# Performance work log

Measured on AMD Instinct MI355X. Metric: run time of the kernel, lower is better.

## Reference

```python
import math
import jax, jax.numpy as jnp
from jax import lax
import numpy as np

D_MODEL = 1024
BATCH = 32
SEQ = 256
DEPTH = 2
DEC_BATCH = 4
DEC_SEQ = 4096

GRID_W = 64
CHUNK = 64
SUB = 16
EPS = 1e-6
D_FF = 2816
N_DIR = 2
N_BRANCH = 3
M_HEADS = 4
M_DK = 64
M_DV = 128
G_HEADS = 4
G_DK = 64
G_DV = 128
G_RANK = 16
G_TEMP = 16.0
H_HEADS = 4
H_DE = 64
H_DV = 128
MIX_W = 512

IN_SIZES = (
    M_HEADS * M_DK, M_HEADS * M_DK, M_HEADS * M_DV, M_HEADS * M_DV, N_DIR * 2 * M_HEADS,
    G_HEADS * G_DK, G_HEADS * G_DK, G_HEADS * G_DV, G_HEADS * G_DV, N_DIR * G_RANK,
    H_HEADS * H_DE, N_DIR * H_HEADS * H_DE, H_HEADS * H_DV, H_HEADS * H_DV,
    N_BRANCH * D_MODEL,
)
IN_COLS = sum(IN_SIZES)


def rmsnorm(x, w):
    x32 = x.astype(jnp.float32)
    y = x32 * lax.rsqrt(jnp.mean(x32 * x32, axis=-1, keepdims=True) + EPS)
    return y.astype(x.dtype) * w


def head_rmsnorm(x, w, n_heads):
    b, t, wd = x.shape
    xh = x.reshape(b, t, n_heads, wd // n_heads).astype(jnp.float32)
    xh = xh * lax.rsqrt(jnp.mean(xh * xh, axis=-1, keepdims=True) + EPS)
    return xh.reshape(b, t, wd) * w.astype(jnp.float32)


def to_heads(x, n_heads):
    b, t, _ = x.shape
    return x.reshape(b, t, n_heads, -1).transpose(0, 2, 1, 3)


def from_heads(x):
    b, h, t, d = x.shape
    return x.transpose(0, 2, 1, 3).reshape(b, t, h * d)


def dir_stack(fwd, bwd):
    return jnp.concatenate([fwd, jnp.flip(bwd, axis=2)], axis=1)


def dir_merge(o, n_heads):
    return o[:, :n_heads] + jnp.flip(o[:, n_heads:], axis=2)


def to_chunks(x):
    b, h, t = x.shape[:3]
    x = x.reshape(b, h, t // CHUNK, CHUNK, *x.shape[3:])
    return jnp.moveaxis(x, 2, 0)


def from_chunks(y):
    y = jnp.moveaxis(y, 0, 2)
    b, h, n, l = y.shape[:4]
    return y.reshape(b, h, n * l, *y.shape[4:])


def gated_linear_scan(q, k, v, log_a, s0):
    nb = CHUNK // SUB
    tri = jnp.tril(jnp.ones((SUB, SUB), bool))
    blk_lower = jnp.tril(jnp.ones((nb, nb), bool), -1)

    def step(s, inp):
        qc, kc, vc, la = inp
        b, h, l, dk = qc.shape
        dv = vc.shape[-1]
        g = jnp.cumsum(la, axis=2)
        o_inter = jnp.einsum('bhld,bhde->bhle', qc * jnp.exp(g), s)
        qs = qc.reshape(b, h, nb, SUB, dk)
        ks = kc.reshape(b, h, nb, SUB, dk)
        gs = g.reshape(b, h, nb, SUB, dk)
        vs = vc.reshape(b, h, nb, SUB, dv)
        g_end = gs[:, :, :, -1]
        q_off = qs[:, :, :, None] * jnp.exp(jnp.minimum(gs[:, :, :, None] - g_end[:, :, None, :, None], 0.0))
        k_off = ks * jnp.exp(g_end[:, :, :, None] - gs)
        a_off = jnp.einsum('bhijtd,bhjsd->bhijts', q_off, k_off) * blk_lower[:, :, None, None]
        o_off = jnp.einsum('bhijts,bhjse->bhite', a_off, vs)
        decay = jnp.exp(jnp.minimum(gs[:, :, :, :, None] - gs[:, :, :, None, :], 0.0))
        a_diag = jnp.einsum('bhntd,bhntsd,bhnsd->bhnts', qs, decay, ks) * tri
        o_diag = jnp.einsum('bhnts,bhnse->bhnte', a_diag, vs)
        o = o_inter + (o_off + o_diag).reshape(b, h, l, dv)
        g_last = g[:, :, -1]
        s_new = jnp.exp(g_last)[..., None] * s + jnp.einsum(
            'bhld,bhle->bhde', kc * jnp.exp(g_last[:, :, None] - g), vc)
        return s_new, o

    s_fin, o = lax.scan(step, s0, (to_chunks(q), to_chunks(k), to_chunks(v), to_chunks(log_a)))
    return from_chunks(o), s_fin


def mlstm_scan(q, k, v, log_i, log_f, c0, n0, m0):
    tri = jnp.tril(jnp.ones((CHUNK, CHUNK), bool))

    def step(carry, inp):
        c, n, m = carry
        qc, kc, vc, lic, lfc = inp
        b = jnp.cumsum(lfc, axis=-1)
        d = jnp.where(tri, b[..., :, None] - b[..., None, :] + lic[..., None, :], -jnp.inf)
        inter = b + m[..., None]
        m_t = jnp.maximum(inter, jnp.max(d, axis=-1))
        w = jnp.exp(d - m_t[..., None])
        sc = jnp.einsum('bhtd,bhsd->bhts', qc, kc) * w
        e_inter = jnp.exp(inter - m_t)
        num = jnp.einsum('bhts,bhse->bhte', sc, vc) + e_inter[..., None] * jnp.einsum('bhtd,bhde->bhte', qc, c)
        den = jnp.sum(sc, axis=-1) + e_inter * jnp.einsum('bhtd,bhd->bht', qc, n)
        h = num / jnp.maximum(jnp.abs(den), jnp.exp(-m_t))[..., None]
        b_last = b[..., -1]
        lw = b_last[..., None] - b + lic
        m_new = jnp.maximum(b_last + m, jnp.max(lw, axis=-1))
        ws = jnp.exp(lw - m_new[..., None])
        dec = jnp.exp(b_last + m - m_new)
        c_new = dec[..., None, None] * c + jnp.einsum('bhs,bhsd,bhse->bhde', ws, kc, vc)
        n_new = dec[..., None] * n + jnp.einsum('bhs,bhsd->bhd', ws, kc)
        return (c_new, n_new, m_new), h

    (c1, n1, m1), h = lax.scan(step, (c0, n0, m0), (to_chunks(q), to_chunks(k), to_chunks(v),
                                                  to_chunks(log_i), to_chunks(log_f)))
    return from_chunks(h), (c1, n1, m1)


def swiglu(h, w_in, w_out):
    gate, up = jnp.split(jnp.einsum('btd,df->btf', h, w_in), 2, axis=-1)
    return jnp.einsum('btf,fd->btd', jax.nn.silu(gate) * up, w_out)


def grid_position(n_tokens):
    rows = n_tokens // GRID_W
    quarter = D_MODEL // 4
    freqs = jnp.exp(-math.log(10000.0) * jnp.arange(quarter, dtype=jnp.float32) / quarter)
    r = jnp.arange(rows, dtype=jnp.float32)[:, None] * freqs
    cl = jnp.arange(GRID_W, dtype=jnp.float32)[:, None] * freqs
    r_emb = jnp.concatenate([jnp.sin(r), jnp.cos(r)], axis=-1)
    c_emb = jnp.concatenate([jnp.sin(cl), jnp.cos(cl)], axis=-1)
    emb = jnp.concatenate([jnp.broadcast_to(r_emb[:, None], (rows, GRID_W, D_MODEL // 2)),
                           jnp.broadcast_to(c_emb[None], (rows, GRID_W, D_MODEL // 2))], axis=-1)
    return emb.reshape(rows * GRID_W, D_MODEL)


def mixer(h, st, w_in, gate_bias_m, gla_w_up, gla_b, lb, head_norm, w_branch, w_out):
    f32 = jnp.float32
    b, t, _ = h.shape
    proj = jnp.einsum('btd,dc->btc', h, w_in).astype(f32)
    split_at = [int(s) for s in np.cumsum(IN_SIZES)[:-1]]
    (mq, mk, mv, mo, mif, gq, gk, gv, gr, glr, hq, hf, hv, hg, mg) = jnp.split(proj, split_at, axis=-1)
    c0, n0, m0, sg0, sh0 = [s.astype(f32) for s in st]

    q = to_heads(mq, M_HEADS) * (M_DK ** -0.5)
    k = to_heads(mk, M_HEADS)
    v = to_heads(mv, M_HEADS)
    gates = mif.reshape(b, t, N_DIR, 2, M_HEADS) + gate_bias_m.astype(f32)
    log_i = gates[:, :, :, 0].transpose(0, 2, 3, 1)
    log_f = jax.nn.log_sigmoid(gates[:, :, :, 1]).transpose(0, 2, 3, 1)
    h_m, (c1, n1, m1) = mlstm_scan(dir_stack(q, q), dir_stack(k, k), dir_stack(v, v),
                                   dir_stack(log_i[:, 0], log_i[:, 1]), dir_stack(log_f[:, 0], log_f[:, 1]),
                                   c0, n0, m0)
    y_m = jax.nn.sigmoid(mo) * head_rmsnorm(from_heads(dir_merge(h_m, M_HEADS)), head_norm[0], M_HEADS)

    q = to_heads(gq, G_HEADS) * (G_DK ** -0.5)
    k = to_heads(gk, G_HEADS)
    v = to_heads(gv, G_HEADS)
    la = jax.nn.log_sigmoid(jnp.einsum('btzr,zrc->btzc', glr.reshape(b, t, N_DIR, G_RANK), gla_w_up.astype(f32))
                            + gla_b.astype(f32)) / G_TEMP
    o_g, sg1 = gated_linear_scan(dir_stack(q, q), dir_stack(k, k), dir_stack(v, v),
                                 dir_stack(to_heads(la[:, :, 0], G_HEADS), to_heads(la[:, :, 1], G_HEADS)), sg0)
    y_g = jax.nn.silu(gr) * head_rmsnorm(from_heads(dir_merge(o_g, G_HEADS)), head_norm[1], G_HEADS)

    z = hf.reshape(b, t, N_DIR, H_HEADS * H_DE)
    lb = lb.astype(f32)
    log_fh = jnp.log(lb + (1.0 - lb) * jax.nn.sigmoid(z))
    key_h = (1.0 - lb) * jax.nn.sigmoid(-z)
    q = to_heads(hq, H_HEADS)
    i_v = to_heads(jax.nn.silu(hv), H_HEADS)
    o_h, sh1 = gated_linear_scan(dir_stack(q, q),
                                 dir_stack(to_heads(key_h[:, :, 0], H_HEADS), to_heads(key_h[:, :, 1], H_HEADS)),
                                 dir_stack(i_v, i_v),
                                 dir_stack(to_heads(log_fh[:, :, 0], H_HEADS), to_heads(log_fh[:, :, 1], H_HEADS)),
                                 sh0)
    y_h = jax.nn.silu(hg) * head_rmsnorm(from_heads(dir_merge(o_h, H_HEADS)), head_norm[2], H_HEADS)

    ys = jnp.stack([y_m, y_g, y_h], axis=2).astype(h.dtype)
    branch = jnp.einsum('btnc,ncd->btnd', ys, w_branch)
    merge_gate = jax.nn.sigmoid(mg).reshape(b, t, N_BRANCH, D_MODEL).astype(h.dtype)
    out = jnp.einsum('btd,de->bte', jnp.sum(merge_gate * branch, axis=2), w_out)
    return out.astype(h.dtype), (c1, n1, m1, sg1, sh1)


def trunk_layer(x, mod, pos, st, norm_pre, norm_post, w_ffn_in, w_ffn_out, w_in, gate_bias_m,
                gla_w_up, gla_b, lb, head_norm, w_branch, w_out):
    md = [mod[:, :, i] for i in range(9)]

    def modulate(x_, i, j):
        return rmsnorm(x_, norm_pre[j]) * (1.0 + md[i + 1]) + md[i]

    h = modulate(x, 0, 0)
    x = x + 0.5 * md[2] * rmsnorm(swiglu(h, w_ffn_in[0], w_ffn_out[0]), norm_post[0])
    h = modulate(x, 3, 1)
    if pos is not None:
        h = h + pos
    y, st = mixer(h, st, w_in, gate_bias_m, gla_w_up, gla_b, lb, head_norm, w_branch, w_out)
    x = x + md[5] * rmsnorm(y, norm_post[1])
    h = modulate(x, 6, 2)
    x = x + 0.5 * md[8] * rmsnorm(swiglu(h, w_ffn_in[1], w_ffn_out[1]), norm_post[2])
    return x, st


def setup_inputs(seed: int = 0) -> dict:
    key = jax.random.key(seed)
    ks = jax.random.split(key, 23)

    def nrm(k, shape, s):
        return jax.random.normal(k, shape, jnp.float32) * s

    gb = nrm(ks[16], (DEPTH, N_DIR, 2, M_HEADS), 1.0)
    mlstm_gate_bias = gb * jnp.array([0.1, 0.5], jnp.float32)[:, None] + jnp.array([0.0, 3.0], jnp.float32)[:, None]
    return {
        "x_prompt": nrm(ks[0], (BATCH, SEQ, D_MODEL), 1.0),
        "x_sample": nrm(ks[1], (DEC_BATCH, DEC_SEQ, D_MODEL), 1.0),
        "c": nrm(ks[2], (DEC_BATCH, D_MODEL), 1.0),
# ... rest of the reference not shown
```

## Files before the change

### kernel.hip

```cpp
#include <hip/hip_runtime.h>
#include <hip/hip_cooperative_groups.h>
#include <cstdio>
#include <cstdint>
namespace cg = cooperative_groups;

namespace pg8 {
#define PG8_LAS __attribute__((address_space(3)))
typedef unsigned short bf16_t;
typedef short bf16x8 __attribute__((ext_vector_type(8)));
typedef float f32x4 __attribute__((ext_vector_type(4)));
typedef unsigned u32x4 __attribute__((ext_vector_type(4)));
typedef unsigned u32x2 __attribute__((ext_vector_type(2)));
constexpr int BM = 256, BK = 64, HALF = 128, HTB = HALF * BK * 2, STAGE_BYTES = 8 * HTB, NXCD = 8, WGM = 8;

__host__ __device__ __forceinline__ int lds_byte(int r, int c) { const int st = (r >> 4) * 2 + (c >> 5), rr = r & 15, cc = c & 31, ob = rr * 64 + cc * 2; return st * 1024 + (ob ^ (((ob >> 9) & 1) << 5)); }
__host__ __device__ __forceinline__ void stage_rc(int b, int& R, int& C) { const int st = b / 1024, sb = b % 1024, swz = sb ^ (((sb >> 9) & 1) << 5); R = (st >> 1) * 16 + swz / 64; C = (st & 1) * 32 + (swz % 64) / 2; }
__host__ __device__ __forceinline__ int perm32(int rho) { const int n = rho >> 4, i = rho & 15; return 8 * (i >> 2) + 4 * n + (i & 3); }

struct Unit { int pm, pn; };
template <int M_, int N_, int K_, int LDA_, int LDB_> struct GemmT { const bf16_t* A; const bf16_t* Bt; static constexpr int M = M_, N = N_, K = K_, lda = LDA_, ldb = LDB_; };

template <int M_, int N_, int ADIV, int AMUL, int KS = 1> struct StaticOrderT {
    static constexpr int nM = M_ / BM, nN = N_ / BM, nwg = nM * nN;
    int G, c;
// ... 425 lines not shown

struct ItemInfo { int br, dir, head, seq, c, T, NC; };
__device__ __forceinline__ ItemInfo item_info(int g, int it) { ItemInfo I; const int hdb = it % 24, cgl = it / 24; I.br = hdb >> 3; I.dir = (hdb >> 2) & 1; I.head = hdb & 3;
    I.T = g < 2 ? 4096 : 256; I.NC = I.T >> 6; I.seq = cgl / I.NC; I.c = cgl % I.NC; return I; }
__device__ __forceinline__ int item_row(const ItemInfo& I, int s) { const int tau = I.c * 64 + s; return I.seq * I.T + (I.dir ? I.T - 1 - tau : tau); }
__device__ __forceinline__ float lb_of(const Args& a, int l, int ch) { if (l == 0) return 0.f; const float g0 = inp(a, I_HGAM)[ch], g1 = inp(a, I_HGAM)[256 + ch]; return 1.0f / (1.0f + expf(g0 - g1)); }

template <bool NEEDQ>
__device__ __forceinline__ void load_gated(const Args& a, const bf16_t* P, const ItemInfo& I, int l, int d, int sg, float (&qv)[8], float (&kv)[8], float (&la)[8]) {
    const int ch = I.head * 64 + d;
    if (I.br == 1) {
        float wup[16];
        const float* wp = inp(a, I_GWUP) + ((size_t)(l * 2 + I.dir) * 16) * 256 + ch;
#pragma unroll
        for (int r = 0; r < 16; ++r) wup[r] = wp[r * 256];
        const float gb = inp(a, I_GLB)[(l * 2 + I.dir) * 256 + ch];
#pragma unroll
        for (int i = 0; i < 8; ++i) { const bf16_t* pr = P + (size_t)item_row(I, 8 * sg + i) * PN;
            const u32x4 g0 = *(const u32x4*)(pr + C_GLR + I.dir * 16), g1 = *(const u32x4*)(pr + C_GLR + I.dir * 16 + 8);
            float z = gb;
            z += bflo(g0.x) * wup[0] + bfhi(g0.x) * wup[1] + bflo(g0.y) * wup[2] + bfhi(g0.y) * wup[3] + bflo(g0.z) * wup[4] + bfhi(g0.z) * wup[5] + bflo(g0.w) * wup[6] + bfhi(g0.w) * wup[7];
            z += bflo(g1.x) * wup[8] + bfhi(g1.x) * wup[9] + bflo(g1.y) * wup[10] + bfhi(g1.y) * wup[11] + bflo(g1.z) * wup[12] + bfhi(g1.z) * wup[13] + bflo(g1.w) * wup[14] + bfhi(g1.w) * wup[15];
            la[i] = logsigf_(z) * (1.0f / 16.0f);
            if (NEEDQ) qv[i] = bf2f(pr[C_GQ + ch]) * 0.125f; kv[i] = bf2f(pr[C_GK + ch]); }
    } else {
        const float lb = lb_of(a, l, ch);
#pragma unroll
        for (int i = 0; i < 8; ++i) { const bf16_t* pr = P + (size_t)item_row(I, 8 * sg + i) * PN;
            const float z = bf2f(pr[C_HF + I.dir * 256 + ch]); const float sg_ = sigmoidf_(z);
            la[i] = (lb == 0.f) ? logsigf_(z) : __logf(lb + (1.0f - lb) * sg_);
            if (NEEDQ) qv[i] = bf2f(pr[C_HQ + ch]) * 1.0f;
            kv[i] = (1.0f - lb) * (1.0f - sg_); }
    }
}
template <bool NEEDQ>
__device__ __forceinline__ void load_mlstm(const Args& a, const bf16_t* P, const ItemInfo& I, int l, int d, int sg, float (&qv)[8], float (&kv)[8], float (&lf)[8], float (&li)[8]) {
    const float bi = inp(a, I_GB)[((l * 2 + I.dir) * 2 + 0) * 4 + I.head], bf_ = inp(a, I_GB)[((l * 2 + I.dir) * 2 + 1) * 4 + I.head];
#pragma unroll
    for (int i = 0; i < 8; ++i) { const bf16_t* pr = P + (size_t)item_row(I, 8 * sg + i) * PN;
        li[i] = bf2f(pr[C_MIF + I.dir * 8 + I.head]) + bi; lf[i] = logsigf_(bf2f(pr[C_MIF + I.dir * 8 + 4 + I.head]) + bf_);
        if (NEEDQ) qv[i] = bf2f(pr[C_MQ + I.head * 64 + d]) * 0.125f; kv[i] = bf2f(pr[C_MK + I.head * 64 + d]); }
}
__device__ __forceinline__ void stage_vT(const bf16_t* P, const ItemInfo& I, LAS bf16_t* Y, int pitch, int tid) {
    const int s = tid >> 3, eg = tid & 7; const int vb = I.br == 0 ? C_MV : (I.br == 1 ? C_GV : C_HV);
    const bf16_t* pv = P + (size_t)item_row(I, s) * PN + vb + I.head * 128 + 16 * eg;
    const u32x4 v0 = *(const u32x4*)pv, v1 = *(const u32x4*)(pv + 8);
    const unsigned wds[8] = {v0.x, v0.y, v0.z, v0.w, v1.x, v1.y, v1.z, v1.w};
#pragma unroll
    for (int i = 0; i < 8; ++i) { float x0 = bflo(wds[i]), x1 = bfhi(wds[i]); if (I.br == 2) { x0 = siluf_(x0); x1 = siluf_(x1); }
        Y[(16 * eg + 2 * i) * pitch + s] = (bf16_t)f2bf(x0); Y[(16 * eg + 2 * i + 1) * pitch + s] = (bf16_t)f2bf(x1); }
}
__device__ __forceinline__ bf16x8 ldfrag(const LAS bf16_t* T, int pitch, int row0, int k0, int lane) { return *(const LAS bf16x8*)(T + (row0 + (lane & 15)) * pitch + k0 + 8 * (lane >> 4)); }

__device__ __forceinline__ void scan_s1(const Args& a, LAS unsigned char* lds, int l, int g, int it) {
    int tid_ = threadIdx.x; asm volatile("" : "+v"(tid_)); const int tid = tid_, d = tid & 63, lane = d, sg = __builtin_amdgcn_readfirstlane(tid >> 6);
    const ItemInfo I = item_info(g, it);
    const bf16_t* P = (const bf16_t*)(a.ws + WS_BIG);
    bf16_t* US = (bf16_t*)(a.ws + WS_BIG + BIG_US) + (size_t)it * 8192;
    float* DEC = (float*)(a.ws + WS_DEC) + (size_t)it * 64; float* SC = (float*)(a.ws + WS_SC) + (size_t)it * 4;
    LAS bf16_t* XT = (LAS bf16_t*)lds;
    LAS bf16_t* YV = (LAS bf16_t*)(lds + 9216);
    LAS float* TOT = (LAS float*)(lds + 9216 + 20736);
    LAS float* TMX = TOT + 512;
    float qv[8], kv[8], x0[8], x1[8];
    if (I.br == 0) {
        load_mlstm<false>(a, P, I, l, d, sg, qv, kv, x0, x1);
        float run = 0.f;
#pragma unroll
        for (int i = 0; i < 8; ++i) { run += x0[i]; x0[i] = run; }
        TOT[sg * 64 + d] = run; LDS_WAIT(); __syncthreads();
        float pre = 0.f, tot = 0.f;
#pragma unroll
        for (int w = 0; w < 8; ++w) { const float t = TOT[w * 64 + d]; if (w < sg) pre += t; tot += t; }
        float mx = -3.0e38f;
#pragma unroll
        for (int i = 0; i < 8; ++i) { x0[i] = tot - (pre + x0[i]) + x1[i]; mx = fmaxf(mx, x0[i]); }
        TMX[sg * 64 + d] = mx; LDS_WAIT(); __syncthreads();
        float mlw = -3.0e38f;
#pragma unroll
        for (int w = 0; w < 8; ++w) mlw = fmaxf(mlw, TMX[w * 64 + d]);
#pragma unroll
        for (int i = 0; i < 8; ++i) kv[i] *= __expf(x0[i] - mlw);
        if (tid == 0) { SC[0] = mlw; SC[1] = tot; }
        for (int idx = tid; idx < 16 * 64; idx += 512) YV[(128 + (idx >> 6)) * 72 + (idx & 63)] = (bf16_t)((idx >> 6) == 0 ? 0x3F80 : 0);
    } else {
        load_gated<false>(a, P, I, l, d, sg, qv, kv, x0);
        float run = 0.f;
#pragma unroll
        for (int i = 0; i < 8; ++i) { run += x0[i]; x0[i] = run; }
        TOT[sg * 64 + d] = run; LDS_WAIT(); __syncthreads();
        float pre = 0.f, tot = 0.f;
#pragma unroll
        for (int w = 0; w < 8; ++w) { const float t = TOT[w * 64 + d]; if (w < sg) pre += t; tot += t; }
#pragma unroll
        for (int i = 0; i < 8; ++i) kv[i] *= __expf(tot - (pre + x0[i]));
        if (sg == 0) DEC[d] = __expf(tot);
    }
    { u32x4 w; w.x = pk2(kv[0], kv[1]); w.y = pk2(kv[2], kv[3]); w.z = pk2(kv[4], kv[5]); w.w = pk2(kv[6], kv[7]); *(LAS u32x4*)(XT + d * 72 + 8 * sg) = w; }
    stage_vT(P, I, YV, 72, tid);
    LDS_WAIT(); __syncthreads();
    f32x4 acc[4];
#pragma unroll
    for (int mt = 0; mt < 4; ++mt) acc[mt] = (f32x4){0.f, 0.f, 0.f, 0.f};
#pragma unroll
    for (int ks = 0; ks < 2; ++ks) { const bf16x8 b = ldfrag(YV, 72, 16 * sg, 32 * ks, lane);
#pragma unroll
        for (int mt = 0; mt < 4; ++mt) acc[mt] = __builtin_amdgcn_mfma_f32_16x16x32_bf16(ldfrag(XT, 72, 16 * mt, 32 * ks, lane), b, acc[mt], 0, 0, 0); }
    { const int e = 16 * sg + (lane & 15);
#pragma unroll
      for (int mt = 0; mt < 4; ++mt) { u32x2 o; o.x = pk2(acc[mt][0], acc[mt][1]); o.y = pk2(acc[mt][2], acc[mt][3]); *(u32x2*)(US + e * 64 + 16 * mt + 4 * (lane >> 4)) = o; } }
    if (I.br == 0 && sg < 4) {
        f32x4 an = (f32x4){0.f, 0.f, 0.f, 0.f};
#pragma unroll
        for (int ks = 0; ks < 2; ++ks) an = __builtin_amdgcn_mfma_f32_16x16x32_bf16(ldfrag(XT, 72, 16 * sg, 32 * ks, lane), ldfrag(YV, 72, 128, 32 * ks, lane), an, 0, 0, 0);
        if ((lane & 15) == 0) { const int d0 = 16 * sg + 4 * (lane >> 4); DEC[d0] = an[0]; DEC[d0 + 1] = an[1]; DEC[d0 + 2] = an[2]; DEC[d0 + 3] = an[3]; }
    }
    __syncthreads();
}

__device__ __forceinline__ void scan_s2(const Args& a, int l, int g) {
    const int T = g < 2 ? 4096 : 256, NC = T >> 6, nseq = g < 2 ? 2 : 32, nslot = nseq * 24 * 1024;
    bf16_t* USb = (bf16_t*)(a.ws + WS_BIG + BIG_US); float* DECb = (float*)(a.ws + WS_DEC); float* SCb = (float*)(a.ws + WS_SC);
    int tid_ = threadIdx.x; asm volatile("" : "+v"(tid_));
    for (int slot = blockIdx.x * 512 + tid_; slot < nslot; slot += gridDim.x * 512) {
        const int sub = slot & 1023, stream = slot >> 10, hdb = stream % 24, seq = stream / 24, br = hdb >> 3, dir = (hdb >> 2) & 1, head = hdb & 3;
        const int e = sub >> 3, d0 = (sub & 7) * 8;
        float S[8], nst[8], mst = 0.f;
#pragma unroll
        for (int i = 0; i < 8; ++i) { S[i] = 0.f; nst[i] = 0.f; }
        if (g < 2) { const int b = g * 2 + seq; const size_t sidx = (size_t)((b * 2 + l) * 2 + dir) * 4 + head;
            const float* sp = (br == 0 ? inp(a, I_SC) : (br == 1 ? inp(a, I_SG) : inp(a, I_SH))) + sidx * 8192;
#pragma unroll
            for (int i = 0; i < 8; ++i) S[i] = sp[(d0 + i) * 128 + e];
            if (br == 0) { mst = inp(a, I_SM)[sidx];
#pragma unroll
                for (int i = 0; i < 8; ++i) nst[i] = inp(a, I_SN)[sidx * 64 + d0 + i]; } }
        const bool nrow = (br == 0) && (e == 0);
        for (int c0 = 0; c0 < NC; c0 += 4) {
            u32x4 ub[4]; f32x4 q0[4], q1[4]; float m0[4], m1[4];
#pragma unroll
            for (int j = 0; j < 4; ++j) { const size_t it = (size_t)(seq * NC + c0 + j) * 24 + hdb;
                ub[j] = *(const u32x4*)(USb + it * 8192 + e * 64 + d0);
                if (br == 0) { m0[j] = SCb[it * 4]; m1[j] = SCb[it * 4 + 1]; }
                if (br != 0 || nrow) { q0[j] = *(const f32x4*)(DECb + it * 64 + d0); q1[j] = *(const f32x4*)(DECb + it * 64 + d0 + 4); } }
#pragma unroll
            for (int j = 0; j < 4; ++j) { const size_t it = (size_t)(seq * NC + c0 + j) * 24 + hdb;
                bf16_t* p = USb + it * 8192 + e * 64 + d0; float* dec = DECb + it * 64 + d0; float* sc = SCb + it * 4;
                const u32x4 u = ub[j];
                const float uu[8] = {bflo(u.x), bfhi(u.x), bflo(u.y), bfhi(u.y), bflo(u.z), bfhi(u.z), bflo(u.w), bfhi(u.w)};
                { u32x4 w; w.x = pk2(S[0], S[1]); w.y = pk2(S[2], S[3]); w.z = pk2(S[4], S[5]); w.w = pk2(S[6], S[7]); *(u32x4*)p = w; }
                if (br == 0) {
                    const float mlw = m0[j], bl = m1[j]; const float mn = fmaxf(bl + mst, mlw); const float fa = __expf(bl + mst - mn), fb = __expf(mlw - mn);
                    if (nrow) { const f32x4 n0 = q0[j], n1 = q1[j];
                        *(f32x4*)dec = (f32x4){nst[0], nst[1], nst[2], nst[3]}; *(f32x4*)(dec + 4) = (f32x4){nst[4], nst[5], nst[6], nst[7]};
                        const float nn[8] = {n0.x, n0.y, n0.z, n0.w, n1.x, n1.y, n1.z, n1.w};
#pragma unroll
                        for (int i = 0; i < 8; ++i) nst[i] = fa * nst[i] + fb * nn[i];
                        if (d0 == 0) sc[2] = mst; }
#pragma unroll
                    for (int i = 0; i < 8; ++i) S[i] = fa * S[i] + fb * uu[i];
                    mst = mn;
                } else {
                    const f32x4 a0 = q0[j], a1 = q1[j]; const float dd[8] = {a0.x, a0.y, a0.z, a0.w, a1.x, a1.y, a1.z, a1.w};
#pragma unroll
                    for (int i = 0; i < 8; ++i) S[i] = dd[i] * S[i] + uu[i];
                }
            }
        }
        if (g == 2) { const size_t sidx = (size_t)((seq * 2 + l) * 2 + dir) * 4 + head;
            float* op = a.out + (br == 0 ? OFF_C : (br == 1 ? OFF_G : OFF_H)) + sidx * 8192;
#pragma unroll
            for (int i = 0; i < 8; ++i) op[(d0 + i) * 128 + e] = S[i];
            if (nrow) {
#pragma unroll
                for (int i = 0; i < 8; ++i) a.out[OFF_N + sidx * 64 + d0 + i] = nst[i];
                if (d0 == 0) a.out[OFF_M + sidx] = mst; } }
    }
}

constexpr int S3_QO = 0, S3_KO = 23040, S3_G = 41472, S3_XA = 57856, S3_YV = 75264, S3_TOT = 114432, S3_VEC = 116480;
__device__ __forceinline__ void scan_s3(const Args& a, LAS unsigned char* lds, int l, int g, int it2) {
    int tid_ = threadIdx.x; asm volatile("" : "+v"(tid_)); const int tid = tid_, d = tid & 63, lane = d, sg = __builtin_amdgcn_readfirstlane(tid >> 6);
    const int hb = it2 % 12, cgl = it2 / 12; ItemInfo I; I.br = hb >> 2; I.head = hb & 3; I.T = g < 2 ? 4096 : 256; I.NC = I.T >> 6; I.seq = cgl / I.NC; const int cn = cgl % I.NC; I.dir = 0; I.c = cn;
    const bf16_t* P = (const bf16_t*)(a.ws + WS_BIG);
    LAS bf16_t* QO = (LAS bf16_t*)(lds + S3_QO); LAS bf16_t* KO = (LAS bf16_t*)(lds + S3_KO); LAS float* G = (LAS float*)(lds + S3_G);
    LAS bf16_t* XA = (LAS bf16_t*)(lds + S3_XA); LAS bf16_t* YV = (LAS bf16_t*)(lds + S3_YV); LAS float* TOT = (LAS float*)(lds + S3_TOT);
    LAS float* Bv = (LAS float*)(lds + S3_VEC); LAS float* LIv = Bv + 64; LAS float* MT = Bv + 128; LAS float* EI = Bv + 192;
    stage_vT(P, I, YV, 136, tid);
    f32x4 osum[4];
#pragma unroll
    for (int nt = 0; nt < 4; ++nt) osum[nt] = (f32x4){0.f, 0.f, 0.f, 0.f};
  for (int dir = 0; dir < 2; ++dir) {
    I.dir = dir; I.c = dir ? I.NC - 1 - cn : cn;
    const int it = (I.seq * I.NC + I.c) * 24 + I.br * 8 + dir * 4 + I.head;
#define RV(x) (dir ? 63 - (x) : (x))
    const bf16_t* US = (const bf16_t*)(a.ws + WS_BIG + BIG_US) + (size_t)it * 8192;
    const float* DEC = (const float*)(a.ws + WS_DEC) + (size_t)it * 64; const float* SC = (const float*)(a.ws + WS_SC) + (size_t)it * 4;
    float qv[8], kv[8], x0[8], x1[8];
    { const int e = tid >> 2, part = tid & 3; const u32x4 s0 = *(const u32x4*)(US + e * 64 + 16 * part), s1 = *(const u32x4*)(US + e * 64 + 16 * part + 8);
      *(LAS u32x4*)(YV + e * 136 + 64 + 16 * part) = s0; *(LAS u32x4*)(YV + e * 136 + 64 + 16 * part + 8) = s1; }
    const int bi = sg >> 1;
    f32x4 acc[4];
#pragma unroll
    for (int nt = 0; nt < 4; ++nt) acc[nt] = (f32x4){0.f, 0.f, 0.f, 0.f};
    if (I.br != 0) {
        load_gated<true>(a, P, I, l, d, sg, qv, kv, x0);
        float run = 0.f;
#pragma unroll
        for (int i = 0; i < 8; ++i) { run += x0[i]; x0[i] = run; }
        TOT[sg * 64 + d] = run; LDS_WAIT(); __syncthreads();
        float pre = 0.f;
#pragma unroll
        for (int w = 0; w < 8; ++w) { const float t = TOT[w * 64 + d]; if (w < sg) pre += t; }
#pragma unroll
        for (int i = 0; i < 8; ++i) { x0[i] += pre; const int s = 8 * sg + i; G[s * 64 + d] = x0[i]; XA[RV(s) * 136 + 64 + d] = (bf16_t)f2bf(qv[i] * __expf(x0[i])); }
        LDS_WAIT(); __syncthreads();
        const float gs = bi ? G[(16 * bi - 1) * 64 + d] : 0.f, geo = G[(16 * bi + 15) * 64 + d];
        float gej[3];
#pragma unroll
        for (int j = 0; j < 3; ++j) gej[j] = G[(16 * j + 15) * 64 + d];
#pragma unroll
        for (int i = 0; i < 8; ++i) { const int tt = 8 * (sg & 1) + i;
            QO[(6 + bi) * 1152 + tt * 72 + d] = (bf16_t)f2bf(qv[i] * __expf(x0[i] - gs));
            KO[(4 + bi) * 1152 + tt * 72 + d] = (bf16_t)f2bf(kv[i] * __expf(fminf(gs - x0[i], 80.f)));
            KO[bi * 1152 + tt * 72 + d] = (bf16_t)f2bf(kv[i] * __expf(geo - x0[i]));
#pragma unroll
            for (int j = 0; j < 3; ++j) if (j < bi) QO[(bi * (bi - 1) / 2 + j) * 1152 + tt * 72 + d] = (bf16_t)f2bf(qv[i] * __expf(fminf(x0[i] - gej[j], 0.f))); }
        LDS_WAIT(); __syncthreads();
#pragma unroll
        for (int jj = 0; jj < 2; ++jj) { const int j = 2 * (sg & 1) + jj; f32x4 t = (f32x4){0.f, 0.f, 0.f, 0.f};
            if (j <= bi) { const int qt = (j == bi) ? 6 + bi : bi * (bi - 1) / 2 + j, kt = (j == bi) ? 4 + bi : j;
#pragma unroll
                for (int ks = 0; ks < 2; ++ks) t = __builtin_amdgcn_mfma_f32_16x16x32_bf16(ldfrag(QO + qt * 1152, 72, 0, 32 * ks, lane), ldfrag(KO + kt * 1152, 72, 0, 32 * ks, lane), t, 0, 0, 0); }
#pragma unroll
            for (int r = 0; r < 4; ++r) { const int tl = 4 * (lane >> 4) + r, sl = lane & 15; float v = t[r]; if (j == bi && sl > tl) v = 0.f;
                XA[RV(16 * bi + tl) * 136 + RV(16 * j + sl)] = (bf16_t)f2bf(v); } }
        LDS_WAIT(); __syncthreads();
    } else {
        load_mlstm<true>(a, P, I, l, d, sg, qv, kv, x0, x1);
        float run = 0.f;
#pragma unroll
        for (int i = 0; i < 8; ++i) { run += x0[i]; x0[i] = run; }
        TOT[sg * 64 + d] = run;
        for (int idx = tid; idx < 16 * 128; idx += 512) { const int r = idx >> 7, k = idx & 127; YV[(128 + r) * 136 + k] = (bf16_t)(r == 0 ? (k < 64 ? 0x3F80u : f2bf(DEC[k - 64])) : 0u); }
        LDS_WAIT(); __syncthreads();
        float pre = 0.f;
#pragma unroll
        for (int w = 0; w < 8; ++w) { const float t = TOT[w * 64 + d]; if (w < sg) pre += t; }
#pragma unroll
        for (int i = 0; i < 8; ++i) { x0[i] += pre; const int s = 8 * sg + i; if (d == 0) { Bv[s] = x0[i]; LIv[s] = x1[i]; }
            QO[s * 72 + d] = (bf16_t)f2bf(qv[i]); KO[s * 72 + d] = (bf16_t)f2bf(kv[i]); }
        LDS_WAIT(); __syncthreads();
        if (tid < 64) { float rn = -3.0e38f; for (int s = 0; s <= tid; ++s) rn = fmaxf(rn, LIv[s] - Bv[s]);
            const float bt = Bv[tid], inter = bt + SC[2], mt = fmaxf(inter, bt + rn); MT[RV(tid)] = mt; EI[RV(tid)] = __expf(inter - mt); }
        f32x4 t2[2];
#pragma unroll
        for (int jj = 0; jj < 2; ++jj) { const int j = 2 * (sg & 1) + jj; t2[jj] = (f32x4){0.f, 0.f, 0.f, 0.f};
            if (j <= bi) {
#pragma unroll
                for (int ks = 0; ks < 2; ++ks) t2[jj] = __builtin_amdgcn_mfma_f32_16x16x32_bf16(ldfrag(QO, 72, 16 * bi, 32 * ks, lane), ldfrag(KO, 72, 16 * j, 32 * ks, lane), t2[jj], 0, 0, 0); } }
        LDS_WAIT(); __syncthreads();
#pragma unroll
        for (int jj = 0; jj < 2; ++jj) { const int j = 2 * (sg & 1) + jj;
#pragma unroll
            for (int r = 0; r < 4; ++r) { const int t = 16 * bi + 4 * (lane >> 4) + r, s = 16 * j + (lane & 15); float v = 0.f;
                if (s <= t) v = t2[jj][r] * __expf(Bv[t] - Bv[s] + LIv[s] - MT[RV(t)]);
                XA[RV(t) * 136 + RV(s)] = (bf16_t)f2bf(v); } }
#pragma unroll
        for (int i = 0; i < 8; ++i) { const int s = 8 * sg + i; XA[RV(s) * 136 + 64 + d] = (bf16_t)f2bf(qv[i] * EI[RV(s)]); }
        LDS_WAIT(); __syncthreads();
    }
    f32x4 accd[4];
#pragma unroll
    for (int nt = 0; nt < 4; ++nt) accd[nt] = (f32x4){0.f, 0.f, 0.f, 0.f};
#pragma unroll
    for (int ks = 0; ks < 4; ++ks) { const bf16x8 av = ldfrag(YV, 136, 16 * sg, 32 * ks, lane);
        bf16x8 ad = av; if (I.br == 0) ad = ldfrag(YV, 136, 128, 32 * ks, lane);
#pragma unroll
        for (int nt = 0; nt < 4; ++nt) { const bf16x8 bx = ldfrag(XA, 136, 16 * nt, 32 * ks, lane);
            acc[nt] = __builtin_amdgcn_mfma_f32_16x16x32_bf16(av, bx, acc[nt], 0, 0, 0);
            if (I.br == 0) accd[nt] = __builtin_amdgcn_mfma_f32_16x16x32_bf16(ad, bx, accd[nt], 0, 0, 0); } }
#pragma unroll
    for (int nt = 0; nt < 4; ++nt) { const int t = 16 * nt + (lane & 15); f32x4 o = acc[nt];
        if (I.br == 0) { const float den = __shfl(accd[nt][0], lane & 15); const float dn = fmaxf(fabsf(den), __expf(-MT[t])); o = o * (1.0f / dn); }
        osum[nt] = osum[nt] + o; }
    __syncthreads();
#undef RV
  }
    LAS float* RED = TOT;
#pragma unroll
    for (int nt = 0; nt < 4; ++nt) { float ss = (osum[nt][0] * osum[nt][0] + osum[nt][1] * osum[nt][1]) + (osum[nt][2] * osum[nt][2] + osum[nt][3] * osum[nt][3]);
        ss += __shfl_xor(ss, 16); ss += __shfl_xor(ss, 32);
        if (lane < 16) RED[sg * 64 + 16 * nt + lane] = ss; }
    LDS_WAIT(); __syncthreads();
    const int e0 = 16 * sg + 4 * (lane >> 4); const int gcol = (I.br == 0 ? C_MO : (I.br == 1 ? C_GR : C_HG)) + I.head * 128 + e0;
    const f32x4 hw = *(const f32x4*)(inp(a, I_HN) + (size_t)(l * 3 + I.br) * 512 + I.head * 128 + e0);
    bf16_t* YSo = (bf16_t*)(a.ws + WS_A) + (size_t)g * GROWS * 1536;
#pragma unroll
    for (int nt = 0; nt < 4; ++nt) { const int t = 16 * nt + (lane & 15); float tot = 0.f;
#pragma unroll
        for (int w = 0; w < 8; ++w) tot += RED[w * 64 + t];
        const float rr = rsqrtf(tot * (1.0f / 128.0f) + EPSN);
        const int lr = I.seq * I.T + 64 * cn + t;
        const u32x2 gt = *(const u32x2*)(P + (size_t)lr * PN + gcol);
        const float gv[4] = {bflo(gt.x), bfhi(gt.x), bflo(gt.y), bfhi(gt.y)}; float y[4];
#pragma unroll
        for (int r = 0; r < 4; ++r) { const float gg = I.br == 0 ? sigmoidf_(gv[r]) : siluf_(gv[r]); y[r] = gg * (osum[nt][r] * rr) * hw[r]; }
// ... 54 lines not shown
            const int lane = tid & 63, wave = __builtin_amdgcn_readfirstlane(tid >> 6), gw = blockIdx.x * 8 + wave;
            unsigned char* ws = a.ws; asm volatile("" : "+s"(ws));
            float* mod = (float*)(ws + WS_MOD); const float* modl = mod + (size_t)l * 5 * 9216;
            bf16_t* XN = (bf16_t*)(ws + WS_XN); bf16_t* BIG = (bf16_t*)(ws + WS_BIG); float* Y = (float*)(ws + WS_A); bf16_t* YS = (bf16_t*)(ws + WS_A);
            unsigned char* wb = ws + WS_W; const int G = gridDim.x, NGW = G * 8;
            const int kind = (st == ST_F1IN || st == ST_F2IN) ? 0 : (st == ST_F1OUT || st == ST_OUT || st == ST_F2OUT) ? 1 : (st == ST_ROWA || st == ST_ROWB || st == ST_ROWC) ? 2 : (st == ST_BR) ? 3 : (st == ST_MG) ? 4 : 5 + ((st - ST_G0) % 4);
            const int g = (st >= ST_G0 && st < ST_BR) ? (st - ST_G0) / 4 : 0;
            switch (kind) {
            case 0: {
#ifndef SKIP_G0
                const int f = st == ST_F1IN ? 0 : 1; EpiSwiGLU E{BIG, DFF};
                for (int rep = 0; rep < REP_G; ++rep) run_gemm<MTOT, NFF2, D, D, D, 0, 0, 1>(lds, XN, (const bf16_t*)(wb + W_FFIN) + (size_t)f * NFF2 * D, E);
#endif
                break; }
            case 1: {
#ifndef SKIP_G1
                EpiBf16 E{(bf16_t*)Y, D, 4, (size_t)MTOT * D};
                for (int rep = 0; rep < REP_G; ++rep)
                if (st == ST_OUT) run_gemm<MTOT, 2 * D, 1536, 3072, 3072, 4, 1536, 2>(lds, BIG, (const bf16_t*)(wb + W_O3), E);
                else run_gemm<MTOT, 2 * D, DFF / 2, DFF, DFF, 4, DFF / 2, 2>(lds, BIG, (const bf16_t*)(wb + W_FFOUT) + (size_t)(st == ST_F1OUT ? 0 : 1) * D * DFF, E);
#endif
                break; }
            case 2: {
#ifndef SKIP_ROW
                RowOp op{}; op.has_y = 1; op.mdg_base = modl + (st == ST_ROWA ? 2 : st == ST_ROWB ? 5 : 8) * D; op.coef = st == ST_ROWB ? 1.0f : 0.5f;
                op.npost = inp(a, I_NPOST) + (size_t)(l * 3 + (st == ST_ROWA ? 0 : st == ST_ROWB ? 1 : 2)) * D; op.src_input = (l == 0 && st == ST_ROWA) ? 1 : 0;
                if (st == ST_ROWA) { op.has_xn = 1; op.npre = inp(a, I_NPRE) + (size_t)(l * 3 + 1) * D; op.md_base = modl; op.si = 3; op.add_pos = 1; }
                else if (st == ST_ROWB) { op.has_xn = 1; op.npre = inp(a, I_NPRE) + (size_t)(l * 3 + 2) * D; op.md_base = modl; op.si = 6; op.add_pos = 0; }
                else { op.has_xn = (l == 0) ? 1 : 0; op.npre = inp(a, I_NPRE) + (size_t)3 * D; op.md_base = mod + (size_t)5 * 9216; op.si = 0; op.add_pos = 0; }
                rowwise_all(a, op, gw, NGW, lane);
                if (st == ST_ROWC && l == 0) { __syncthreads(); convert_weights(a, lds, 1, gw, NGW, lane, wave); }
#endif
                break; }
            case 3: {
#ifndef SKIP_G3
                EpiBf16 E{BIG, 3072, 0, 0};
                for (int rep = 0; rep < REP_G; ++rep) run_gemm<MTOT, 3072, 512, 1536, 512, 4, 512, 1>(lds, YS, (const bf16_t*)(wb + W_B), E);
#endif
                break; }
            case 4: {
#ifndef SKIP_G4
                EpiGateMul E{BIG, 3072};
                run_gemm<MTOT, MGN, D, D, D, 0, 0, 1>(lds, XN, (const bf16_t*)(wb + W_MG), E);
#endif
                break; }
            case 5: {
#ifndef SKIP_G3
                EpiBf16 E{BIG, PN, 0, 0};
                for (int rep = 0; rep < REP_G; ++rep) run_gemm<GROWS, PN, D, D, D, 0, 0, 1>(lds, XN + (size_t)g * GROWS * D, (const bf16_t*)(wb + W_P), E);
#endif
                break; }
            case 6: {
#ifndef SKIP_S1
                for (int rep = 0; rep < REP_S1; ++rep) for (int it = blockIdx.x; it < 3072; it += G) scan_s1(a, lds, l, g, it);
#endif
                break; }
            case 7: {
#ifndef SKIP_S2
                scan_s2(a, l, g);
#endif
                break; }
            case 8: {
#ifndef SKIP_S3
                for (int rep = 0; rep < REP_S3; ++rep) for (int it = blockIdx.x; it < 1536; it += G) scan_s3(a, lds, l, g, it);
#endif
                break; }
            default: break;
            }
            if (st != ST_BR) xcd_barrier_ni((unsigned*)a.ws, 131072 + 352); else { asm volatile("s_waitcnt vmcnt(0)" ::: "memory"); __syncthreads(); }
#ifdef EXTRA_SYNC
            xcd_barrier_ni((unsigned*)a.ws, 131072 + 352);
#endif
        }
    }
}

extern "C" void kernel_launch(void* const* d_in, const int* in_sizes, int n_in, void* d_out, int out_size, void* d_ws, size_t ws_size, hipStream_t stream) {
    static int grid = 0;
    if (grid == 0) {
        if (n_in != 23 || ws_size < WS_END) { fprintf(stderr, "kernel_launch: unexpected n_in %d / ws_size %zu (need %zu)\n", n_in, ws_size, (size_t)WS_END); grid = -1; return; }
        int dev = 0, cus = 0, per_cu = 0;
        hipGetDevice(&dev); hipDeviceGetAttribute(&cus, hipDeviceAttributeMultiprocessorCount, dev);
        hipFuncSetAttribute((const void*)mk_fwd, hipFuncAttributeMaxDynamicSharedMemorySize, LDS_BYTES);
        hipOccupancyMaxActiveBlocksPerMultiprocessor(&per_cu, (const void*)mk_fwd, 512, LDS_BYTES);
        (void)hipGetLastError();
        if (per_cu < 1) per_cu = 1;
        grid = cus;
    }
    if (grid < 0) return;
    if (hipMemsetAsync(d_ws, 0, 16384, stream) != hipSuccess) { fprintf(stderr, "memset failed\n"); return; }
    Args a{};
    for (int i = 0; i < 23; ++i) a.in[i] = (const float*)d_in[i];
    a.out = (float*)d_out; a.ws = (unsigned char*)d_ws;
    void* args[] = {&a};
    hipError_t e = hipLaunchCooperativeKernel((const void*)mk_fwd, dim3(grid), dim3(512), args, LDS_BYTES, stream);
    if (e != hipSuccess) fprintf(stderr, "cooperative launch failed: %s (grid %d)\n", hipGetErrorString(e), grid);
}
```

Baseline: 5.432 ms.

## Prefetch next scan item's raw inputs into registers during current item

Scan stages s1 and s3 now load the next work item's q/k/gate/V/state data into registers (a Raw struct) while computing the current item, so global-memory latency is overlapped with compute. In s3 the backward-direction item's inputs are also fetched mid-item, and gate preprocessing is rebuilt from raw bf16 values using readlane broadcasts. This increases register pressure and may reduce occupancy or cause spills. It also drops the REP_S1/REP_S3 repeat loops, and the mLSTM DEC row is now written from a prefetched per-lane value.

Measured after the change: 5.222 ms. -3.9%, faster.

```diff
diff --git a/kernel.hip b/kernel.hip
--- a/kernel.hip
+++ b/kernel.hip
@@ -501,7 +501,66 @@
 }
 __device__ __forceinline__ bf16x8 ldfrag(const LAS bf16_t* T, int pitch, int row0, int k0, int lane) { return *(const LAS bf16x8*)(T + (row0 + (lane & 15)) * pitch + k0 + 8 * (lane >> 4)); }
 
-__device__ __forceinline__ void scan_s1(const Args& a, LAS unsigned char* lds, int l, int g, int it) {
+struct Raw { bf16_t q[8], k[8], z[8]; unsigned g0, g1; float wup[16]; float p0, p1, nc, mc; u32x4 s0, s1; };
+template <bool NEEDQ, bool NEEDS>
+__device__ __forceinline__ void raw_load(const Args& a, const bf16_t* P, const ItemInfo& I, int l, int it, int tid, Raw& R) {
+    const int d = tid & 63, lane = d, sg = __builtin_amdgcn_readfirstlane(tid >> 6), ch = I.head * 64 + d;
+    const int qc = I.br == 0 ? C_MQ : (I.br == 1 ? C_GQ : C_HQ), kc = I.br == 0 ? C_MK : (I.br == 1 ? C_GK : C_HF + I.dir * 256);
+#pragma unroll
+    for (int i = 0; i < 8; ++i) { const bf16_t* pr = P + (size_t)item_row(I, 8 * sg + i) * PN;
+        if (NEEDQ) R.q[i] = pr[qc + ch];
+        R.k[i] = pr[kc + ch]; }
+    if (I.br == 1) {
+        R.g0 = P[(size_t)item_row(I, 8 * sg + (lane >> 4)) * PN + C_GLR + I.dir * 16 + (lane & 15)];
+        R.g1 = P[(size_t)item_row(I, 8 * sg + 4 + (lane >> 4)) * PN + C_GLR + I.dir * 16 + (lane & 15)];
+        const float* wp = inp(a, I_GWUP) + ((size_t)(l * 2 + I.dir) * 16) * 256 + ch;
+#pragma unroll
+        for (int r = 0; r < 16; ++r) R.wup[r] = wp[r * 256];
+        R.p0 = inp(a, I_GLB)[(l * 2 + I.dir) * 256 + ch];
+    } else if (I.br == 0) {
+        R.g0 = P[(size_t)item_row(I, 8 * sg + (lane & 7)) * PN + C_MIF + I.dir * 8 + ((lane >> 3) & 1) * 4 + I.head];
+        R.p0 = inp(a, I_GB)[((l * 2 + I.dir) * 2 + 0) * 4 + I.head]; R.p1 = inp(a, I_GB)[((l * 2 + I.dir) * 2 + 1) * 4 + I.head];
+    } else R.p0 = lb_of(a, l, ch);
+    if (NEEDS) { const bf16_t* US = (const bf16_t*)(a.ws + WS_BIG + BIG_US) + (size_t)it * 8192; const int e = tid >> 2, part = tid & 3;
+        R.s0 = *(const u32x4*)(US + e * 64 + 16 * part); R.s1 = *(const u32x4*)(US + e * 64 + 16 * part + 8);
+        if (I.br == 0) { R.nc = ((const float*)(a.ws + WS_DEC))[(size_t)it * 64 + d]; R.mc = ((const float*)(a.ws + WS_SC))[(size_t)it * 4 + 2]; } }
+}
+__device__ __forceinline__ float rl_bf(unsigned v, int ln) { return __uint_as_float(((unsigned)__builtin_amdgcn_readlane((int)v, ln)) << 16); }
+template <bool NEEDQ>
+__device__ __forceinline__ void gated_from_raw(const Raw& R, const ItemInfo& I, float (&qv)[8], float (&kv)[8], float (&la)[8]) {
+    if (I.br == 1) {
+#pragma unroll
+        for (int i = 0; i < 8; ++i) { float z = R.p0; const unsigned src = i < 4 ? R.g0 : R.g1;
+#pragma unroll
+            for (int r = 0; r < 16; ++r) z += rl_bf(src, (i & 3) * 16 + r) * R.wup[r];
+            la[i] = logsigf_(z) * (1.0f / 16.0f);
+            if (NEEDQ) qv[i] = bf2f(R.q[i]) * 0.125f; kv[i] = bf2f(R.k[i]); }
+    } else { const float lb = R.p0;
+#pragma unroll
+        for (int i = 0; i < 8; ++i) { const float z = bf2f(R.k[i]); const float sg_ = sigmoidf_(z);
+            la[i] = (lb == 0.f) ? logsigf_(z) : __logf(lb + (1.0f - lb) * sg_);
+            if (NEEDQ) qv[i] = bf2f(R.q[i]) * 1.0f;
+            kv[i] = (1.0f - lb) * (1.0f - sg_); }
+    }
+}
+template <bool NEEDQ>
+__device__ __forceinline__ void mlstm_from_raw(const Raw& R, float (&qv)[8], float (&kv)[8], float (&lf)[8], float (&li)[8]) {
+#pragma unroll
+    for (int i = 0; i < 8; ++i) { li[i] = rl_bf(R.g0, i) + R.p0; lf[i] = logsigf_(rl_bf(R.g0, 8 + i) + R.p1);
+        if (NEEDQ) qv[i] = bf2f(R.q[i]) * 0.125f; kv[i] = bf2f(R.k[i]); }
+}
+__device__ __forceinline__ void v_load(const bf16_t* P, const ItemInfo& I, int tid, u32x4& v0, u32x4& v1) {
+    const int s = tid >> 3, eg = tid & 7; const int vb = I.br == 0 ? C_MV : (I.br == 1 ? C_GV : C_HV);
+    const bf16_t* pv = P + (size_t)item_row(I, s) * PN + vb + I.head * 128 + 16 * eg; v0 = *(const u32x4*)pv; v1 = *(const u32x4*)(pv + 8);
+}
+__device__ __forceinline__ void v_store(int br, LAS bf16_t* Y, int pitch, int tid, const u32x4& v0, const u32x4& v1) {
+    const int s = tid >> 3, eg = tid & 7; const unsigned wds[8] = {v0.x, v0.y, v0.z, v0.w, v1.x, v1.y, v1.z, v1.w};
+#pragma unroll
+    for (int i = 0; i < 8; ++i) { float x0 = bflo(wds[i]), x1 = bfhi(wds[i]); if (br == 2) { x0 = siluf_(x0); x1 = siluf_(x1); }
+        Y[(16 * eg + 2 * i) * pitch + s] = (bf16_t)f2bf(x0); Y[(16 * eg + 2 * i + 1) * pitch + s] = (bf16_t)f2bf(x1); }
+}
+
+__device__ __forceinline__ void scan_s1(const Args& a, LAS unsigned char* lds, int l, int g, int it, const Raw& R, const u32x4& pv0, const u32x4& pv1) {
     int tid_ = threadIdx.x; asm volatile("" : "+v"(tid_)); const int tid = tid_, d = tid & 63, lane = d, sg = __builtin_amdgcn_readfirstlane(tid >> 6);
     const ItemInfo I = item_info(g, it);
     const bf16_t* P = (const bf16_t*)(a.ws + WS_BIG);
@@ -513,7 +572,7 @@
     LAS float* TMX = TOT + 512;
     float qv[8], kv[8], x0[8], x1[8];
     if (I.br == 0) {
-        load_mlstm<false>(a, P, I, l, d, sg, qv, kv, x0, x1);
+        mlstm_from_raw<false>(R, qv, kv, x0, x1);
         float run = 0.f;
 #pragma unroll
         for (int i = 0; i < 8; ++i) { run += x0[i]; x0[i] = run; }
@@ -533,7 +592,7 @@
         if (tid == 0) { SC[0] = mlw; SC[1] = tot; }
         for (int idx = tid; idx < 16 * 64; idx += 512) YV[(128 + (idx >> 6)) * 72 + (idx & 63)] = (bf16_t)((idx >> 6) == 0 ? 0x3F80 : 0);
     } else {
-        load_gated<false>(a, P, I, l, d, sg, qv, kv, x0);
+        gated_from_raw<false>(R, I, qv, kv, x0);
         float run = 0.f;
 #pragma unroll
         for (int i = 0; i < 8; ++i) { run += x0[i]; x0[i] = run; }
@@ -546,7 +605,7 @@
         if (sg == 0) DEC[d] = __expf(tot);
     }
     { u32x4 w; w.x = pk2(kv[0], kv[1]); w.y = pk2(kv[2], kv[3]); w.z = pk2(kv[4], kv[5]); w.w = pk2(kv[6], kv[7]); *(LAS u32x4*)(XT + d * 72 + 8 * sg) = w; }
-    stage_vT(P, I, YV, 72, tid);
+    v_store(I.br, YV, 72, tid, pv0, pv1);
     LDS_WAIT(); __syncthreads();
     f32x4 acc[4];
 #pragma unroll
@@ -628,14 +687,16 @@
 }
 
 constexpr int S3_QO = 0, S3_KO = 23040, S3_G = 41472, S3_XA = 57856, S3_YV = 75264, S3_TOT = 114432, S3_VEC = 116480;
-__device__ __forceinline__ void scan_s3(const Args& a, LAS unsigned char* lds, int l, int g, int it2) {
+__device__ __forceinline__ void scan_s3(const Args& a, LAS unsigned char* lds, int l, int g, int it2, int it2n, Raw& Rc, u32x4& pv0, u32x4& pv1) {
     int tid_ = threadIdx.x; asm volatile("" : "+v"(tid_)); const int tid = tid_, d = tid & 63, lane = d, sg = __builtin_amdgcn_readfirstlane(tid >> 6);
     const int hb = it2 % 12, cgl = it2 / 12; ItemInfo I; I.br = hb >> 2; I.head = hb & 3; I.T = g < 2 ? 4096 : 256; I.NC = I.T >> 6; I.seq = cgl / I.NC; const int cn = cgl % I.NC; I.dir = 0; I.c = cn;
     const bf16_t* P = (const bf16_t*)(a.ws + WS_BIG);
     LAS bf16_t* QO = (LAS bf16_t*)(lds + S3_QO); LAS bf16_t* KO = (LAS bf16_t*)(lds + S3_KO); LAS float* G = (LAS float*)(lds + S3_G);
     LAS bf16_t* XA = (LAS bf16_t*)(lds + S3_XA); LAS bf16_t* YV = (LAS bf16_t*)(lds + S3_YV); LAS float* TOT = (LAS float*)(lds + S3_TOT);
     LAS float* Bv = (LAS float*)(lds + S3_VEC); LAS float* LIv = Bv + 64; LAS float* MT = Bv + 128; LAS float* EI = Bv + 192;
-    stage_vT(P, I, YV, 136, tid);
+    v_store(I.br, YV, 136, tid, pv0, pv1);
+    ItemInfo In; { const int hbn = it2n % 12, cgn = it2n / 12; In.br = hbn >> 2; In.head = hbn & 3; In.T = I.T; In.NC = I.NC; In.seq = cgn / I.NC; In.c = cgn % I.NC; In.dir = 0; }
+    v_load(P, In, tid, pv0, pv1);
     f32x4 osum[4];
 #pragma unroll
     for (int nt = 0; nt < 4; ++nt) osum[nt] = (f32x4){0.f, 0.f, 0.f, 0.f};
@@ -643,17 +704,18 @@
     I.dir = dir; I.c = dir ? I.NC - 1 - cn : cn;
     const int it = (I.seq * I.NC + I.c) * 24 + I.br * 8 + dir * 4 + I.head;
 #define RV(x) (dir ? 63 - (x) : (x))
-    const bf16_t* US = (const bf16_t*)(a.ws + WS_BIG + BIG_US) + (size_t)it * 8192;
-    const float* DEC = (const float*)(a.ws + WS_DEC) + (size_t)it * 64; const float* SC = (const float*)(a.ws + WS_SC) + (size_t)it * 4;
     float qv[8], kv[8], x0[8], x1[8];
-    { const int e = tid >> 2, part = tid & 3; const u32x4 s0 = *(const u32x4*)(US + e * 64 + 16 * part), s1 = *(const u32x4*)(US + e * 64 + 16 * part + 8);
-      *(LAS u32x4*)(YV + e * 136 + 64 + 16 * part) = s0; *(LAS u32x4*)(YV + e * 136 + 64 + 16 * part + 8) = s1; }
+    const Raw R = Rc;
+    { const int e = tid >> 2, part = tid & 3; *(LAS u32x4*)(YV + e * 136 + 64 + 16 * part) = R.s0; *(LAS u32x4*)(YV + e * 136 + 64 + 16 * part + 8) = R.s1; }
+    { ItemInfo It = dir ? In : I; if (!dir) { It.dir = 1; It.c = I.NC - 1 - cn; }
+      const int itt = (It.seq * It.NC + It.c) * 24 + It.br * 8 + It.dir * 4 + It.head;
+      raw_load<true, true>(a, P, It, l, itt, tid, Rc); }
     const int bi = sg >> 1;
     f32x4 acc[4];
 #pragma unroll
     for (int nt = 0; nt < 4; ++nt) acc[nt] = (f32x4){0.f, 0.f, 0.f, 0.f};
     if (I.br != 0) {
-        load_gated<true>(a, P, I, l, d, sg, qv, kv, x0);
+        gated_from_raw<true>(R, I, qv, kv, x0);
         float run = 0.f;
 #pragma unroll
         for (int i = 0; i < 8; ++i) { run += x0[i]; x0[i] = run; }
@@ -686,22 +748,23 @@
                 XA[RV(16 * bi + tl) * 136 + RV(16 * j + sl)] = (bf16_t)f2bf(v); } }
         LDS_WAIT(); __syncthreads();
     } else {
-        load_mlstm<true>(a, P, I, l, d, sg, qv, kv, x0, x1);
+        mlstm_from_raw<true>(R, qv, kv, x0, x1);
         float run = 0.f;
 #pragma unroll
         for (int i = 0; i < 8; ++i) { run += x0[i]; x0[i] = run; }
         TOT[sg * 64 + d] = run;
-        for (int idx = tid; idx < 16 * 128; idx += 512) { const int r = idx >> 7, k = idx & 127; YV[(128 + r) * 136 + k] = (bf16_t)(r == 0 ? (k < 64 ? 0x3F80u : f2bf(DEC[k - 64])) : 0u); }
+        for (int idx = tid; idx < 16 * 128; idx += 512) { const int r = idx >> 7, k = idx & 127; YV[(128 + r) * 136 + k] = (bf16_t)(r == 0 ? (k < 64 ? 0x3F80u : 0u) : 0u); }
         LDS_WAIT(); __syncthreads();
         float pre = 0.f;
 #pragma unroll
         for (int w = 0; w < 8; ++w) { const float t = TOT[w * 64 + d]; if (w < sg) pre += t; }
 #pragma unroll
         for (int i = 0; i < 8; ++i) { x0[i] += pre; const int s = 8 * sg + i; if (d == 0) { Bv[s] = x0[i]; LIv[s] = x1[i]; }
+            if (i == 0 && sg == 1) YV[128 * 136 + 64 + d] = (bf16_t)f2bf(R.nc);
             QO[s * 72 + d] = (bf16_t)f2bf(qv[i]); KO[s * 72 + d] = (bf16_t)f2bf(kv[i]); }
         LDS_WAIT(); __syncthreads();
         if (tid < 64) { float rn = -3.0e38f; for (int s = 0; s <= tid; ++s) rn = fmaxf(rn, LIv[s] - Bv[s]);
-            const float bt = Bv[tid], inter = bt + SC[2], mt = fmaxf(inter, bt + rn); MT[RV(tid)] = mt; EI[RV(tid)] = __expf(inter - mt); }
+            const float bt = Bv[tid], inter = bt + R.mc, mt = fmaxf(inter, bt + rn); MT[RV(tid)] = mt; EI[RV(tid)] = __expf(inter - mt); }
         f32x4 t2[2];
 #pragma unroll
         for (int jj = 0; jj < 2; ++jj) { const int j = 2 * (sg & 1) + jj; t2[jj] = (f32x4){0.f, 0.f, 0.f, 0.f};
@@ -862,7 +925,11 @@
                 break; }
             case 6: {
 #ifndef SKIP_S1
-                for (int rep = 0; rep < REP_S1; ++rep) for (int it = blockIdx.x; it < 3072; it += G) scan_s1(a, lds, l, g, it);
+                { const bf16_t* Pp = (const bf16_t*)(ws + WS_BIG); Raw R = {}; u32x4 v0 = {0u, 0u, 0u, 0u}, v1 = v0; int it = blockIdx.x;
+                  { const int itc = it < 3072 ? it : 3071; const ItemInfo I0 = item_info(g, itc); raw_load<false, false>(a, Pp, I0, l, itc, tid, R); v_load(Pp, I0, tid, v0, v1); }
+                  for (; it < 3072; it += G) { const int itn = it + G < 3072 ? it + G : 3071; Raw Rn = {}; u32x4 vn0, vn1;
+                      { const ItemInfo I1 = item_info(g, itn); raw_load<false, false>(a, Pp, I1, l, itn, tid, Rn); v_load(Pp, I1, tid, vn0, vn1); }
+                      scan_s1(a, lds, l, g, it, R, v0, v1); R = Rn; v0 = vn0; v1 = vn1; } }
 #endif
                 break; }
             case 7: {
@@ -872,7 +939,10 @@
                 break; }
             case 8: {
 #ifndef SKIP_S3
-                for (int rep = 0; rep < REP_S3; ++rep) for (int it = blockIdx.x; it < 1536; it += G) scan_s3(a, lds, l, g, it);
+                { const bf16_t* Pp = (const bf16_t*)(ws + WS_BIG); Raw R = {}; u32x4 v0 = {0u, 0u, 0u, 0u}, v1 = v0; int it = blockIdx.x;
+                  { const int itc = it < 1536 ? it : 1535; const int hb = itc % 12, cgl = itc / 12; ItemInfo I0; I0.br = hb >> 2; I0.head = hb & 3; I0.T = g < 2 ? 4096 : 256; I0.NC = I0.T >> 6; I0.seq = cgl / I0.NC; I0.c = cgl % I0.NC; I0.dir = 0;
+                    raw_load<true, true>(a, Pp, I0, l, (I0.seq * I0.NC + I0.c) * 24 + I0.br * 8 + I0.head, tid, R); v_load(Pp, I0, tid, v0, v1); }
+                  for (; it < 1536; it += G) { const int itn = it + G < 1536 ? it + G : 1535; scan_s3(a, lds, l, g, it, itn, R, v0, v1); } }
 #endif
                 break; }
             default: break;
```
